# Performance work log

Hardware: AMD Instinct MI355X
Metric: run time of the kernel (lower is better)

The kernel has to match this reference:

```python
"""Hybrid post-norm (DeepNorm) decoder layer with adaLN conditioning.

Sub-layer 1 (token mixing): differential attention (NoPE, causal) and a chunkwise mLSTM
matrix memory run in parallel on the same adaLN-modulated input. Each branch is projected
to D_MODEL, the branches are merged by per-channel sigmoid gates, and a single output
projection follows.
Sub-layer 2 (channel mixing): PEER product-key retrieval over N_KEYS^2 single-neuron experts.
Each sub-layer: h = LN(x)*(1+scale)+shift ; x <- LN_affine(ALPHA*x + gate*sublayer(h)).

Inputs:  x (BATCH, SEQ, D_MODEL), c (BATCH, D_MODEL), plus the parameters in setup_inputs().
Output:  (BATCH, SEQ, D_MODEL)
"""
import math
import jax, jax.numpy as jnp
from jax import lax
import numpy as np

D_MODEL = 1024
BATCH = 32
SEQ = 2048
DEPTH = 1

DA_HEADS = 8
DA_DK = 64
DA_DV = 2 * DA_DK
Q_BLOCK = 128
ML_HEADS = 4
ML_DK = 128
ML_DV = 256
ML_CHUNK = 128
CONV_K = 4
PEER_HEADS = 8
PEER_TOPK = 16
N_KEYS = 128
N_EXPERTS = N_KEYS * N_KEYS
PEER_DKEY = 128
PEER_CHUNK = 128

DA_QK_W = DA_HEADS * 2 * DA_DK
DA_V_W = DA_HEADS * DA_DV
ML_QK_W = ML_HEADS * ML_DK
ML_V_W = ML_HEADS * ML_DV
IN_SIZES = (DA_QK_W, DA_QK_W, DA_V_W, ML_QK_W, ML_QK_W, ML_V_W, ML_V_W,
            ML_HEADS, ML_HEADS, D_MODEL, D_MODEL)
IN_W = sum(IN_SIZES)

ALPHA = (2 * DEPTH) ** 0.25
BETA = (8 * DEPTH) ** -0.25
LN_EPS = 1e-5


def _split_cols(z, sizes):
    idx = np.cumsum(np.array(sizes))[:-1].tolist()
    return jnp.split(z, idx, axis=-1)


def _layer_norm(x):
    xf = x.astype(jnp.float32)
    mu = jnp.mean(xf, axis=-1, keepdims=True)
    var = jnp.mean(jnp.square(xf - mu), axis=-1, keepdims=True)
    return ((xf - mu) * lax.rsqrt(var + LN_EPS)).astype(x.dtype)


def _rms_norm(x, g):
    xf = x.astype(jnp.float32)
    y = xf * lax.rsqrt(jnp.mean(jnp.square(xf), axis=-1, keepdims=True) + LN_EPS)
    return y * g.astype(jnp.float32)


def _causal_depthwise_conv(x, w, b):
    C = x.shape[-1]
    y = lax.conv_general_dilated(x, w[:, None, :].astype(x.dtype), window_strides=(1,),
                                 padding=[(CONV_K - 1, 0)],
                                 dimension_numbers=('NWC', 'WIO', 'NWC'),
                                 feature_group_count=C)
    return y + b


def _diff_attention(q, k, v, lam, subln_g, lambda_init):
    dtype = v.dtype
    q = jnp.transpose(q, (0, 2, 3, 1, 4))
    k = jnp.transpose(k, (0, 2, 3, 1, 4))
    v = jnp.transpose(v, (0, 2, 1, 3)).astype(jnp.float32)
    S = q.shape[3]
    lamf = lam.astype(jnp.float32)
    lam_val = (jnp.exp(jnp.sum(lamf[0] * lamf[1])) - jnp.exp(jnp.sum(lamf[2] * lamf[3]))
               + lambda_init)
    scale = DA_DK ** -0.5
    outs = []
    for blk in range(S // Q_BLOCK):
        q0 = blk * Q_BLOCK
        kend = q0 + Q_BLOCK
        qb = q[:, :, :, q0:kend]
        kb = k[:, :, :, :kend]
        s = jnp.einsum('bhmqd,bhmkd->bhmqk', qb, kb).astype(jnp.float32) * scale
        mask = jnp.arange(kend)[None, :] <= (q0 + jnp.arange(Q_BLOCK))[:, None]
        p = jax.nn.softmax(jnp.where(mask, s, -jnp.inf), axis=-1)
        a = p[:, :, 0] - lam_val * p[:, :, 1]
        outs.append(jnp.einsum('bhqk,bhkd->bhqd', a, v[:, :, :kend]))
    o = jnp.concatenate(outs, axis=2)
    o = _rms_norm(o, subln_g) * (1.0 - lambda_init)
    B = o.shape[0]
    return jnp.transpose(o, (0, 2, 1, 3)).reshape(B, S, DA_HEADS * DA_DV).astype(dtype)


def _mlstm(q, k, v, i_pre, f_pre, norm_g):
    dtype = v.dtype
    B, S, H, _ = q.shape
    L = ML_CHUNK
    NC = S // L
    q = q.astype(jnp.float32)
    k = k.astype(jnp.float32) * (ML_DK ** -0.5)
    v = v.astype(jnp.float32)
    ig = i_pre.astype(jnp.float32)
    lf = jax.nn.log_sigmoid(f_pre.astype(jnp.float32))

    def to_chunks(t):
        return jnp.transpose(t.reshape(B, NC, L, H, t.shape[-1]), (1, 0, 3, 2, 4))

    def g_chunks(t):
        return jnp.transpose(t.reshape(B, NC, L, H), (1, 0, 3, 2))

    causal = jnp.tril(jnp.ones((L, L), dtype=bool))

    def step(carry, inp):
        C, n, m = carry
        qc, kc, vc, ic, fc = inp
        b = jnp.cumsum(fc, axis=-1)
        Dm = b[..., :, None] - b[..., None, :] + ic[..., None, :]
        Dm = jnp.where(causal, Dm, -jnp.inf)
        m_inter = b + m[..., None]
        m_t = jnp.maximum(m_inter, jnp.max(Dm, axis=-1))
        W = jnp.exp(Dm - m_t[..., None])
        P = W * jnp.einsum('bhtd,bhsd->bhts', qc, kc)
        inter = jnp.exp(m_inter - m_t)
        num = (jnp.einsum('bhts,bhsv->bhtv', P, vc)
               + inter[..., None] * jnp.einsum('bhvd,bhtd->bhtv', C, qc))
        nq = jnp.sum(P, axis=-1) + inter * jnp.einsum('bhd,bhtd->bht', n, qc)
        h = num / jnp.maximum(jnp.abs(nq), jnp.exp(-m_t))[..., None]
        m_new = m_t[..., -1]
        decay = jnp.exp(b[..., -1] + m - m_new)
        w_s = jnp.exp(b[..., -1:] - b + ic - m_new[..., None])
        C_new = decay[..., None, None] * C + jnp.einsum('bhsv,bhsd->bhvd', vc * w_s[..., None], kc)
        n_new = decay[..., None] * n + jnp.einsum('bhs,bhsd->bhd', w_s, kc)
        return (C_new, n_new, m_new), h

    init = (jnp.zeros((B, H, ML_DV, ML_DK), jnp.float32),
            jnp.zeros((B, H, ML_DK), jnp.float32),
            jnp.zeros((B, H), jnp.float32))
    _, hs = lax.scan(step, init, (to_chunks(q), to_chunks(k), to_chunks(v), g_chunks(ig), g_chunks(lf)))
    h = jnp.transpose(hs, (1, 0, 3, 2, 4)).reshape(B, S, H, ML_DV)
    h = _rms_norm(h, norm_g.reshape(H, ML_DV))
    return h.reshape(B, S, H * ML_DV).astype(dtype)


def _peer(h, w_q, sub_keys, u_tab, v_tab):
    B, S, D = h.shape
    T = B * S
    ht = h.reshape(T, D)
    q = (ht @ w_q).reshape(T, PEER_HEADS, 2, PEER_DKEY // 2)
    s = jnp.einsum('thpd,pnd->thpn', q, sub_keys).astype(jnp.float32)
    sv, si = lax.top_k(s, PEER_TOPK)
    cand = (sv[:, :, 0, :, None] + sv[:, :, 1, None, :]).reshape(T, PEER_HEADS, PEER_TOPK * PEER_TOPK)
    cv, ci = lax.top_k(cand, PEER_TOPK)
    i1 = jnp.take_along_axis(si[:, :, 0], ci // PEER_TOPK, axis=-1)
    i2 = jnp.take_along_axis(si[:, :, 1], ci % PEER_TOPK, axis=-1)
    eidx = i1 * N_KEYS + i2
    g = jax.nn.softmax(cv, axis=-1)
    nch = T // PEER_CHUNK

    def expert_block(args):
        hc, ec, gc = args
        uc = u_tab[ec]
        act = jax.nn.gelu(jnp.einsum('cd,chkd->chk', hc, uc), approximate=False)
        vc = v_tab[ec]
        return jnp.einsum('chk,chkd->cd', (gc * act).astype(hc.dtype), vc)

    out = lax.map(expert_block, (ht.reshape(nch, PEER_CHUNK, D),
                                 eidx.reshape(nch, PEER_CHUNK, PEER_HEADS, PEER_TOPK),
                                 g.reshape(nch, PEER_CHUNK, PEER_HEADS, PEER_TOPK)))
    return out.reshape(B, S, D)


def setup_inputs(seed: int = 0) -> dict:
    key = jax.random.key(seed)
    ks = jax.random.split(key, 26)
    f32 = jnp.float32
    nrm = lambda k, shape, s: jax.random.normal(k, shape, f32) * s
    gain = lambda k, shape: 1.0 + 0.02 * jax.random.normal(k, shape, f32)
    b_if = jnp.stack([0.1 * jax.random.normal(ks[4], (DEPTH, ML_HEADS), f32),
                      jnp.linspace(3.0, 6.0, ML_HEADS, dtype=f32)[None, :]
                      + 0.1 * jax.random.normal(ks[5], (DEPTH, ML_HEADS), f32)], axis=1)
    return {
        "x": nrm(ks[0], (BATCH, SEQ, D_MODEL), 1.0),
        "c": nrm(ks[1], (BATCH, D_MODEL), 1.0),
        "w_ada": nrm(ks[2], (DEPTH, D_MODEL, 6 * D_MODEL), 0.5 * D_MODEL ** -0.5),
        "b_ada": nrm(ks[3], (DEPTH, 6 * D_MODEL), 0.02),
        "w_in": nrm(ks[6], (DEPTH, D_MODEL, IN_W), D_MODEL ** -0.5),
        "b_if": b_if,
        "conv_w": nrm(ks[7], (DEPTH, CONV_K, 2 * ML_QK_W), CONV_K ** -0.5),
        "conv_b": nrm(ks[8], (DEPTH, 2 * ML_QK_W), 0.02),
        "da_lambda": nrm(ks[9], (DEPTH, 4, DA_DK), 0.1),
        "da_subln_g": gain(ks[10], (DEPTH, DA_DV)),
        "ml_norm_g": gain(ks[11], (DEPTH, ML_V_W)),
        "w_br_attn": nrm(ks[12], (DEPTH, DA_V_W, D_MODEL), BETA * DA_V_W ** -0.5),
        "w_br_mlstm": nrm(ks[13], (DEPTH, ML_V_W, D_MODEL), BETA * ML_V_W ** -0.5),
        "w_out": nrm(ks[14], (DEPTH, D_MODEL, D_MODEL), BETA * D_MODEL ** -0.5),
        "ln1_g": gain(ks[15], (DEPTH, D_MODEL)),
        "ln1_b": nrm(ks[16], (DEPTH, D_MODEL), 0.02),
        "peer_wq": nrm(ks[17], (DEPTH, D_MODEL, PEER_HEADS * PEER_DKEY), D_MODEL ** -0.5),
        "peer_keys": nrm(ks[18], (DEPTH, 2, N_KEYS, PEER_DKEY // 2), (PEER_DKEY // 2) ** -0.5),
        "peer_u": nrm(ks[19], (DEPTH, N_EXPERTS, D_MODEL), D_MODEL ** -0.5),
        "peer_v": nrm(ks[20], (DEPTH, N_EXPERTS, D_MODEL), BETA * PEER_HEADS ** -0.5),
        "ln2_g": gain(ks[21], (DEPTH, D_MODEL)),
        "ln2_b": nrm(ks[22], (DEPTH, D_MODEL), 0.02),
    }


def reference(x, c, w_ada, b_ada, w_in, b_if, conv_w, conv_b, da_lambda, da_subln_g,
              ml_norm_g, w_br_attn, w_br_mlstm, w_out, ln1_g, ln1_b, peer_wq, peer_keys,
              peer_u, peer_v, ln2_g, ln2_b):
    B, S, D = x.shape
    for l in range(DEPTH):
        mod = jax.nn.silu(c) @ w_ada[l] + b_ada[l]
        sh1, sc1, gt1, sh2, sc2, gt2 = jnp.split(mod[:, None, :], 6, axis=-1)

        h = _layer_norm(x) * (1.0 + sc1) + sh1
        z = h @ w_in[l]
        (da_q, da_k, da_v, ml_q, ml_k, ml_v, ml_o, ml_i, ml_f,
         g_attn, g_ml) = _split_cols(z, IN_SIZES)
        qk = jax.nn.silu(_causal_depthwise_conv(jnp.concatenate([ml_q, ml_k], axis=-1),
                                                conv_w[l], conv_b[l]))
        ml_q, ml_k = jnp.split(qk, 2, axis=-1)
        lambda_init = 0.8 - 0.6 * math.exp(-0.3 * l)
        ya = _diff_attention(da_q.reshape(B, S, DA_HEADS, 2, DA_DK),
                             da_k.reshape(B, S, DA_HEADS, 2, DA_DK),
                             da_v.reshape(B, S, DA_HEADS, DA_DV),
                             da_lambda[l], da_subln_g[l], lambda_init)
        ym = _mlstm(ml_q.reshape(B, S, ML_HEADS, ML_DK),
                    ml_k.reshape(B, S, ML_HEADS, ML_DK),
                    ml_v.reshape(B, S, ML_HEADS, ML_DV),
                    ml_i + b_if[l, 0], ml_f + b_if[l, 1], ml_norm_g[l])
        ym = ym * jax.nn.sigmoid(ml_o)
        y = (jax.nn.sigmoid(g_attn) * (ya @ w_br_attn[l])
             + jax.nn.sigmoid(g_ml) * (ym @ w_br_mlstm[l]))
        x = _layer_norm(ALPHA * x + gt1 * (y @ w_out[l])) * ln1_g[l] + ln1_b[l]

        h = _layer_norm(x) * (1.0 + sc2) + sh2
        yf = _peer(h, peer_wq[l], peer_keys[l], peer_u[l], peer_v[l])
        x = _layer_norm(ALPHA * x + gt2 * yf) * ln2_g[l] + ln2_b[l]
    return x
```

## Files before the change

kernel.hip:

```cpp
#include <hip/hip_runtime.h>
#include <hip/hip_bf16.h>
#include <cstdio>
#include <cstdint>
#include <cmath>

#define LAS __attribute__((address_space(3)))
#define GAS __attribute__((address_space(1)))
typedef unsigned short bf16_t;
typedef short bf16x8 __attribute__((ext_vector_type(8)));
typedef short s16x4 __attribute__((ext_vector_type(4)));
typedef float f32x2 __attribute__((ext_vector_type(2)));
typedef float f32x4 __attribute__((ext_vector_type(4)));
typedef float f32x16 __attribute__((ext_vector_type(16)));
typedef unsigned u32x2 __attribute__((ext_vector_type(2)));
typedef unsigned u32x4 __attribute__((ext_vector_type(4)));
typedef __bf16 bf16x2_t __attribute__((ext_vector_type(2)));
#define DI __device__ __forceinline__

constexpr int BATCH = 32, SEQ = 2048, DM = 1024, TOK = BATCH * SEQ;
constexpr int NZ = 6144;
constexpr int ZC_Q = 0, ZC_K = 1024, ZC_V = 2048, ZC_MQ = 3072, ZC_MK = 3584, ZC_MV = 4096, ZC_MO = 5120;
constexpr int NGATE = 2048;
constexpr int NIN = 8192;
constexpr int IN_W = 8200;
// ... 546 lines not shown
#pragma unroll
            for (int r = 0; r < 16; ++r) acc[ti][r] *= *(const LAS float*)(lds + ib + 4 * (32 * ti + (r & 3) + 8 * (r >> 2))); }
        { MLS_LV;
#pragma unroll
          for (int jj = 0; jj < 2; ++jj) { const int j = st_j0 + jj;
#pragma unroll
            for (int g4 = 0; g4 < 4; ++g4) *(LAS u32x2*)(lds + QI + 8192 * st_i + rowb + 8 * hi + ((64u * j + 16u * g4) ^ f16)) = pp[jj][g4]; } }
        { int tq = tid; OPAQUE(tq);
#pragma unroll
        for (int i = 0; i < 4; ++i) { const int idx = tq + 512 * i, row = idx >> 4, ch = idx & 15; LAS u32x4* p = (LAS u32x4*)(lds + KI + off_b(row, ch)); const u32x4 raw = *p; const float w = sc[F_W + row];
            u32x4 o; o.x = pk2(bf_lo(raw.x) * w, bf_hi(raw.x) * w); o.y = pk2(bf_lo(raw.y) * w, bf_hi(raw.y) * w); o.z = pk2(bf_lo(raw.z) * w, bf_hi(raw.z) * w); o.w = pk2(bf_lo(raw.w) * w, bf_hi(raw.w) * w); *p = o; } }
        __syncthreads();
        { const float decay = sc[F_MISC + 0];
#pragma unroll
          for (int dt = 0; dt < 4; ++dt)
#pragma unroll
            for (int r = 0; r < 16; ++r) CT[dt][r] *= decay; }
#pragma unroll
        for (int ks = 0; ks < 8; ++ks) {
            MLS_LV;
            const unsigned tbv0 = VI + img * 32768 + tr_base(L_, 0) + ((64u * vc) ^ q64), tbv1 = VI + img * 32768 + tr_base(L_, 1) + ((64u * vc) ^ q64);
            const unsigned tbk0 = KI + tr_base(L_, 0), tbk1 = KI + tr_base(L_, 1);
            const bf16x8 bv = cat8(tr_read(lds + tbv0 + 4096 * ks), tr_read(lds + tbv1 + 4096 * ks));
            const unsigned xo = QI + rowb + ((32u * ks) ^ ((16u * hi) ^ f16));
#pragma unroll
            for (int ti = 0; ti < 4; ++ti) if (ks < 2 * (ti + 1)) { const bf16x8 a = *(const LAS bf16x8*)(lds + xo + 8192 * ti); acc[ti] = MFMA32(a, bv, acc[ti]); }
#pragma unroll
            for (int dt = 0; dt < 4; ++dt) { const unsigned cx = (64u * dt) ^ q64; const bf16x8 a = cat8(tr_read(lds + tbk0 + 4096 * ks + cx), tr_read(lds + tbk1 + 4096 * ks + cx)); CT[dt] = MFMA32(a, bv, CT[dt]); }
            __builtin_amdgcn_sched_barrier(0);
        }
        { int tq = tid; OPAQUE(tq); const int t = tq & 127, part = tq >> 7; float d = 0.f;
#pragma unroll
          for (int cc = 0; cc < 4; ++cc) { const u32x4 raw = *(const LAS u32x4*)(lds + QI + off_b(t, 4 * part + cc));
              d += (bf_lo(raw.x) + bf_hi(raw.x)) + (bf_lo(raw.y) + bf_hi(raw.y)) + (bf_lo(raw.z) + bf_hi(raw.z)) + (bf_lo(raw.w) + bf_hi(raw.w)); }
          sc[F_NQ1P + part * 128 + t] = d;
          float nn = 0.f;
          for (int s = 32 * part; s < 32 * part + 32; ++s) nn += bf2f(*(const LAS bf16_t*)(lds + KI + off_b(s, t >> 3) + (t & 7) * 2));
          sc[F_NP + part * 128 + t] = nn;
          if (tid == 0) sc[F_MISC + 1] = sc[F_MISC + 0]; }
        __syncthreads();
        if (tid < 128) { const float nq1 = (sc[F_NQ1P + tid] + sc[F_NQ1P + 128 + tid]) + (sc[F_NQ1P + 256 + tid] + sc[F_NQ1P + 384 + tid]);
            const float nq2 = (sc[F_NQ2P + tid] + sc[F_NQ2P + 128 + tid]) + (sc[F_NQ2P + 256 + tid] + sc[F_NQ2P + 384 + tid]);
            sc[F_DEN + tid] = 1.0f / fmaxf(fabsf(nq1 + sc[F_INTER + tid] * nq2), sc[F_EMT + tid]); }
        __syncthreads();
        u32x4 oraw[8];
        { int tq = tid; OPAQUE(tq);
#pragma unroll
          for (int i = 0; i < 8; ++i) { const int idx = tq + 512 * i, row = idx >> 5, ch = idx & 31; oraw[i] = *(const u32x4*)(Z + (t0 + row) * NZ + hd * 256 + ch * 8 + ZC_MO); } }
        { MLS_LV; const unsigned db = SC + 4 * F_DEN + 16 * hi, hb = VI + 2048 * hi + (32 * wid + r32) * 2;
#pragma unroll
          for (int ti = 0; ti < 4; ++ti)
#pragma unroll
            for (int r = 0; r < 16; ++r) { const int tt = 32 * ti + (r & 3) + 8 * (r >> 2); const float x = acc[ti][r] * *(const LAS float*)(lds + db + 4 * tt);
                *(LAS bf16_t*)(lds + hb + 512 * tt) = (bf16_t)(pk2(x, 0.f) & 0xffffu); } }
        __syncthreads();
        { const int cn = c + 1 < 16 ? c + 1 : 15; MLS_PREFETCH(cn); }
        { int tq = tid; OPAQUE(tq);
          const f32x4 g0 = *(const f32x4*)(norm_g + hd * 256 + (tq & 31) * 8), g1 = *(const f32x4*)(norm_g + hd * 256 + (tq & 31) * 8 + 4);
#pragma unroll
          for (int i = 0; i < 8; ++i) { const int idx = tq + 512 * i, row = idx >> 5, ch = idx & 31;
            const u32x4 hraw = *(const LAS u32x4*)(lds + VI + row * 512 + ch * 16);
            const float h0 = bf_lo(hraw.x), h1 = bf_hi(hraw.x), h2 = bf_lo(hraw.y), h3 = bf_hi(hraw.y), h4 = bf_lo(hraw.z), h5 = bf_hi(hraw.z), h6 = bf_lo(hraw.w), h7 = bf_hi(hraw.w);
            float ssq = (h0 * h0 + h1 * h1) + (h2 * h2 + h3 * h3) + (h4 * h4 + h5 * h5) + (h6 * h6 + h7 * h7);
            ssq += __shfl_xor(ssq, 1); ssq += __shfl_xor(ssq, 2); ssq += __shfl_xor(ssq, 4); ssq += __shfl_xor(ssq, 8); ssq += __shfl_xor(ssq, 16);
            const float rstd = rsqrtf(ssq * (1.0f / 256.0f) + LN_EPS);
            bf16_t* gp = Z + (t0 + row) * NZ + hd * 256 + ch * 8;
            u32x4 o;
            o.x = pk2(h0 * rstd * g0[0] * sigmoidf_(bf_lo(oraw[i].x)), h1 * rstd * g0[1] * sigmoidf_(bf_hi(oraw[i].x)));
            o.y = pk2(h2 * rstd * g0[2] * sigmoidf_(bf_lo(oraw[i].y)), h3 * rstd * g0[3] * sigmoidf_(bf_hi(oraw[i].y)));
            o.z = pk2(h4 * rstd * g1[0] * sigmoidf_(bf_lo(oraw[i].z)), h5 * rstd * g1[1] * sigmoidf_(bf_hi(oraw[i].z)));
            o.w = pk2(h6 * rstd * g1[2] * sigmoidf_(bf_lo(oraw[i].w)), h7 * rstd * g1[3] * sigmoidf_(bf_hi(oraw[i].w)));
            if (!DRY || o.x == 0x12345678u) *(u32x4*)(gp + ZC_MV) = o; } }
    }
    __syncthreads();
}
#undef MLS_LV
#undef MLS_PREFETCH
}
namespace peer {
constexpr int KROW = 144;
constexpr int L_KEYS = 0, L_IDX = 2 * 128 * KROW, LDS_BYTES = L_IDX + 512 * 32;
DI unsigned ordf(float f) { const unsigned u = __float_as_uint(f); return u ^ ((unsigned)((int)u >> 31) | 0x80000000u); }
DI float deord(unsigned k) { return __uint_as_float(k ^ ((~(unsigned)((int)k >> 31)) | 0x80000000u)); }
DI void ins16(unsigned (&L)[16], unsigned v) {
#pragma unroll
    for (int j = 0; j < 16; ++j) { const unsigned t = L[j] > v ? L[j] : v; v = L[j] > v ? v : L[j]; L[j] = t; }
}
DI float gelu_erf(float x) { return 0.5f * x * (1.0f + erff(x * 0.7071067811865476f)); }

DI void stage_keys(LAS unsigned char* lds, const float* keys) {
    for (int i = threadIdx.x; i < 2 * 128 * 8; i += 512) { const int row = i >> 3, ch = i & 7; const float* s = keys + row * 64 + ch * 8;
        const f32x4 a = *(const f32x4*)s, b = *(const f32x4*)(s + 4);
        u32x4 w; w.x = pk2(a[0], a[1]); w.y = pk2(a[2], a[3]); w.z = pk2(b[0], b[1]); w.w = pk2(b[2], b[3]);
        *(LAS u32x4*)(lds + L_KEYS + row * KROW + ch * 16) = w; }
}

DI void select_tile(LAS unsigned char* lds, const bf16_t* QP, int tok0, bf16_t* SELE, float* SELG) {
    int tid_o = threadIdx.x; OPAQUE(tid_o); const int tid = tid_o, lane = tid & 63, r32 = lane & 31, hi = lane >> 5; const int wid = __builtin_amdgcn_readfirstlane(tid >> 6);
    unsigned LA[16], LB[16];
#pragma unroll
    for (int p = 0; p < 2; ++p) {
        unsigned L[16];
#pragma unroll
        for (int i = 0; i < 16; ++i) L[i] = 0u;
        bf16x8 qf[4];
        { const bf16_t* qp = QP + (size_t)(tok0 + r32) * DM + wid * 128 + p * 64 + 8 * hi;
#pragma unroll
          for (int s = 0; s < 4; ++s) qf[s] = *(const bf16x8*)(qp + 16 * s); }
#pragma unroll
        for (int nt = 0; nt < 4; ++nt) {
            f32x16 acc;
#pragma unroll
            for (int r = 0; r < 16; ++r) acc[r] = 0.f;
#pragma unroll
            for (int s = 0; s < 4; ++s) { const bf16x8 a = *(const LAS bf16x8*)(lds + L_KEYS + (p * 128 + 32 * nt + r32) * KROW + (2 * s + hi) * 16); acc = MFMA32(a, qf[s], acc); }
#pragma unroll
            for (int r = 0; r < 16; ++r) ins16(L, (ordf(acc[r]) & ~0x7Fu) | (unsigned)(32 * nt + crow(r, hi)));
        }
        unsigned O[16];
#pragma unroll
        for (int i = 0; i < 16; ++i) O[i] = L[i];
#pragma unroll
        for (int i = 0; i < 16; ++i) ins16(L, (unsigned)__shfl_xor((int)O[i], 32));
#pragma unroll
        for (int i = 0; i < 16; ++i) { if (p == 0) LA[i] = L[i]; else LB[i] = L[i]; }
    }
    unsigned CL[16];
#pragma unroll
    for (int i = 0; i < 16; ++i) CL[i] = 0u;
#pragma unroll
    for (int i = 0; i < 16; ++i) {
        const float sa = deord(LA[i] & ~0x7Fu);
#pragma unroll
        for (int j = 0; j < 16; ++j) if ((i + 1) * (j + 1) <= 16) { const float sb = deord(LB[j] & ~0x7Fu); ins16(CL, (ordf(sa + sb) & ~0xFFu) | (unsigned)(i * 16 + j)); }
    }
    LAS unsigned char* itab = lds + L_IDX + tid * 32;
    { u32x4 wa, wb;
#pragma unroll
      for (int q = 0; q < 4; ++q) { wa[q] = (LA[4 * q] & 0x7Fu) | ((LA[4 * q + 1] & 0x7Fu) << 8) | ((LA[4 * q + 2] & 0x7Fu) << 16) | ((LA[4 * q + 3] & 0x7Fu) << 24);
                                    wb[q] = (LB[4 * q] & 0x7Fu) | ((LB[4 * q + 1] & 0x7Fu) << 8) | ((LB[4 * q + 2] & 0x7Fu) << 16) | ((LB[4 * q + 3] & 0x7Fu) << 24); }
      *(LAS u32x4*)itab = wa; *(LAS u32x4*)(itab + 16) = wb; }
    const float mx = deord(CL[0] & ~0xFFu);
    float ev[16], sum = 0.f;
#pragma unroll
    for (int k = 0; k < 16; ++k) { ev[k] = __expf(deord(CL[k] & ~0xFFu) - mx); sum += ev[k]; }
    const float inv = 1.0f / sum;
    bf16_t* se = SELE + (size_t)(tok0 + r32) * 128 + wid * 16;
    float* sg = SELG + (size_t)(tok0 + r32) * 128 + wid * 16;
#pragma unroll
    for (int k = 0; k < 16; ++k) if ((k >> 3) == hi) { const unsigned code = CL[k] & 0xFFu; const unsigned n1 = itab[code >> 4], n2 = itab[16 + (code & 15u)];
        se[k] = (bf16_t)(n1 * 128u + n2); sg[k] = ev[k] * inv; }
}

DI void u_phase_tile(LAS unsigned char* lds, int tile, int x, const bf16_t* SELE, const unsigned char* H2Q, const unsigned char* U8S, float* PART) {
    int tid_o = threadIdx.x; OPAQUE(tid_o); const int tid = tid_o, lane = tid & 63, j = lane >> 3, c = lane & 7; const int wid = __builtin_amdgcn_readfirstlane(tid >> 6);
    *(LAS u32x4*)(lds + tid * 16) = *(const u32x4*)(SELE + (size_t)tile * 32 * 128 + tid * 8);
    __syncthreads();
    const unsigned char* Us = U8S + (size_t)x * NEXP * 128 + 16 * c;
#pragma unroll 1
    for (int jt = 0; jt < 4; ++jt) {
        const int tk = wid * 4 + jt; const size_t t = (size_t)tile * 32 + tk;
        const u32x4 hq = *(const u32x4*)(H2Q + t * DM + 128 * x + 16 * c);
        const LAS bf16_t* se = (const LAS bf16_t*)lds + tk * 128 + j;
        u32x4 ur[16];
#pragma unroll
        for (int g = 0; g < 16; ++g) { const unsigned e = se[8 * g]; ur[g] = *(const u32x4*)(Us + (size_t)e * 128); }
        float keep0 = 0.f, keep1 = 0.f;
#pragma unroll
        for (int g = 0; g < 16; ++g) {
            int d = __builtin_amdgcn_sdot4((int)ur[g].x, (int)hq.x, 0, false); d = __builtin_amdgcn_sdot4((int)ur[g].y, (int)hq.y, d, false);
            d = __builtin_amdgcn_sdot4((int)ur[g].z, (int)hq.z, d, false); d = __builtin_amdgcn_sdot4((int)ur[g].w, (int)hq.w, d, false);
            d += __shfl_xor(d, 1); d += __shfl_xor(d, 2); d += __shfl_xor(d, 4);
            if ((g & 7) == c) { if (g < 8) keep0 = (float)d; else keep1 = (float)d; }
        }
        float* pp = PART + t * 1024 + x * 128 + 8 * c + j;
        pp[0] = keep0; pp[64] = keep1;
    }
}
DI void red_tokens4(size_t t0, const float* __restrict__ PART, const bf16_t* __restrict__ SELE, const float* __restrict__ SELG, const float* __restrict__ SU, const float* __restrict__ SV,
                    const float* __restrict__ SH, float* __restrict__ COEF, float* __restrict__ CS) {
    const int lane = threadIdx.x & 63;
    float s[4][2], g[4][2], su[4][2], sv[4][2], sh[4];
#pragma unroll
    for (int q = 0; q < 4; ++q) { const size_t t = t0 + q; sh[q] = SH[t];
#pragma unroll
        for (int h = 0; h < 2; ++h) { const int k = lane + 64 * h; const unsigned e = SELE[t * 128 + k]; g[q][h] = SELG[t * 128 + k]; su[q][h] = SU[e]; sv[q][h] = SV[e];
            float a = 0.f;
#pragma unroll
            for (int xx = 0; xx < 8; ++xx) a += PART[t * 1024 + xx * 128 + k];
            s[q][h] = a; } }
#pragma unroll
    for (int q = 0; q < 4; ++q) { const size_t t = t0 + q; float cs = 0.f;
#pragma unroll
        for (int h = 0; h < 2; ++h) { const float cf = g[q][h] * gelu_erf(s[q][h] * su[q][h] * sh[q]) * sv[q][h]; COEF[t * 128 + lane + 64 * h] = cf; cs += cf; }
        cs = wave_sum(cs);
        if (lane == 0) CS[t] = cs; }
}
DI void v_phase_tile(LAS unsigned char* lds, int tile, int x, const bf16_t* SELE, const float* COEF, const float* CS, const unsigned char* V8S, float* YF) {
    int tid_o = threadIdx.x; OPAQUE(tid_o); const int tid = tid_o, lane = tid & 63, j = lane >> 3, c = lane & 7; const int wid = __builtin_amdgcn_readfirstlane(tid >> 6);
    *(LAS u32x4*)(lds + tid * 16) = *(const u32x4*)(SELE + (size_t)tile * 32 * 128 + tid * 8);
    *(LAS u32x4*)(lds + 8192 + tid * 16) = *(const u32x4*)(COEF + (size_t)tile * 32 * 128 + tid * 4);
    *(LAS u32x4*)(lds + 16384 + tid * 16) = *(const u32x4*)(COEF + (size_t)tile * 32 * 128 + 2048 + tid * 4);
    __syncthreads();
    const unsigned char* Vs = V8S + (size_t)x * NEXP * 128 + 16 * c;
#pragma unroll 1
    for (int jt = 0; jt < 4; ++jt) {
        const int tk = wid * 4 + jt; const size_t t = (size_t)tile * 32 + tk;
        const LAS bf16_t* se = (const LAS bf16_t*)lds + tk * 128 + j;
        const LAS float* cf = (const LAS float*)(lds + 8192) + tk * 128 + j;
        u32x4 vr[16];
#pragma unroll
        for (int g = 0; g < 16; ++g) { const unsigned e = se[8 * g]; vr[g] = *(const u32x4*)(Vs + (size_t)e * 128); }
        float acc[16];
#pragma unroll
        for (int i = 0; i < 16; ++i) acc[i] = 0.f;
#pragma unroll
        for (int g = 0; g < 16; ++g) { const float co = cf[8 * g];
#pragma unroll
            for (int i = 0; i < 4; ++i) { const unsigned u = vr[g][i];
                acc[4 * i] += co * (float)(u & 0xffu); acc[4 * i + 1] += co * (float)((u >> 8) & 0xffu); acc[4 * i + 2] += co * (float)((u >> 16) & 0xffu); acc[4 * i + 3] += co * (float)(u >> 24); } }
#pragma unroll
        for (int i = 0; i < 16; ++i) { acc[i] += __shfl_xor(acc[i], 8); acc[i] += __shfl_xor(acc[i], 16); acc[i] += __shfl_xor(acc[i], 32); }
        if (j == 0) { const float off = 128.0f * CS[t]; float* yp = YF + t * DM + 128 * x + 16 * c;
#pragma unroll
            for (int i = 0; i < 4; ++i) { f32x4 o; o[0] = acc[4 * i] - off; o[1] = acc[4 * i + 1] - off; o[2] = acc[4 * i + 2] - off; o[3] = acc[4 * i + 3] - off; *(f32x4*)(yp + 4 * i) = o; } }
    }
}
DI void final_rows2(size_t m0, size_t m1, float* YFOUT, const float* __restrict__ X1, const float* __restrict__ MOD, const float* __restrict__ ln_g, const float* __restrict__ ln_b) {
    const int lane = threadIdx.x & 63;
    f32x4 v[2][4];
#pragma unroll
    for (int r = 0; r < 2; ++r) { const size_t m = r ? m1 : m0; const int b = (int)(m / SEQ);
        const f32x4* yr = (const f32x4*)(YFOUT + m * DM) + lane; const f32x4* xr = (const f32x4*)(X1 + m * DM) + lane; const f32x4* gt = (const f32x4*)(MOD + (size_t)b * MODW + 5 * DM) + lane;
#pragma unroll
        for (int q = 0; q < 4; ++q) v[r][q] = xr[64 * q] * ALPHA_RES + gt[64 * q] * yr[64 * q]; }
#pragma unroll
    for (int r = 0; r < 2; ++r) { const size_t m = r ? m1 : m0; float s = 0.f;
#pragma unroll
        for (int q = 0; q < 4; ++q) s += (v[r][q].x + v[r][q].y) + (v[r][q].z + v[r][q].w);
        const float mean = wave_sum(s) * (1.f / DM); float s2 = 0.f;
#pragma unroll
        for (int q = 0; q < 4; ++q) { v[r][q] = v[r][q] - mean; s2 += (v[r][q].x * v[r][q].x + v[r][q].y * v[r][q].y) + (v[r][q].z * v[r][q].z + v[r][q].w * v[r][q].w); }
        const float rstd = rsqrtf(wave_sum(s2) * (1.f / DM) + LN_EPS);
        f32x4* op = (f32x4*)(YFOUT + m * DM) + lane;
#pragma unroll
        for (int q = 0; q < 4; ++q) op[64 * q] = v[r][q] * rstd * ((const f32x4*)ln_g)[lane + 64 * q] + ((const f32x4*)ln_b)[lane + 64 * q]; }
}
}
constexpr int NWAVES = 8;
#ifndef MK_N_LAUNCHES
#define MK_N_LAUNCHES 1
#endif
constexpr int N_PHASES = 14;
constexpr int RING_BYTES = 147456;
constexpr int MISC_OFF = RING_BYTES;
constexpr int LDS_BYTES = RING_BYTES + 4096;
static_assert(pg8::STAGE_BYTES <= RING_BYTES && datt::LDS_BYTES <= RING_BYTES && mls::LDS_BYTES <= RING_BYTES && peer::LDS_BYTES <= RING_BYTES, "LDS map");

typedef GAS unsigned gu32;
#define RLX_AGENT __ATOMIC_RELAXED, __HIP_MEMORY_SCOPE_AGENT
#define LDS_WAIT() asm volatile("s_waitcnt lgkmcnt(0)" ::: "memory")

#define XB_TMO      128
#define XB_XCNT(j)  (256  + 64 * (j))
#define XB_XSUB(j)  (1280 + 64 * (j))
#define XB_XGEN(j)  (2304 + 64 * (j))
#define XB_TOP      3328
#define XB_TOPGEN   3392
#define XCD_BAR_WORDS 3456
#define XB_SPIN_CAP (1u << 22)
DI unsigned xb_ld(unsigned* p)              { return __hip_atomic_load(p, __ATOMIC_RELAXED, __HIP_MEMORY_SCOPE_AGENT); }
DI unsigned xb_add(unsigned* p, unsigned v) { return __hip_atomic_fetch_add(p, v, __ATOMIC_RELAXED, __HIP_MEMORY_SCOPE_AGENT); }
DI unsigned xb_xcc_id() { return (unsigned)__builtin_amdgcn_s_getreg((3 << 11) | 20) & 0xFu; }
#define XB_SPIN(cond, bar) do { unsigned _sp = 0; while (cond) { __builtin_amdgcn_s_sleep(1); \
    if ((++_sp & 255u) == 0u) { if (xb_ld(&(bar)[XB_TMO])) break; if (_sp > XB_SPIN_CAP) { atomicAdd(&(bar)[XB_TMO], 1u); break; } } } } while (0)
struct XcdBarrier { unsigned* bar; unsigned x; volatile LAS unsigned* st; };
DI XcdBarrier xcd_barrier_post(unsigned* bar, volatile LAS unsigned* st) {
    XcdBarrier b; b.bar = bar; b.x = xb_xcc_id(); b.st = st;
    if (threadIdx.x == 0) st[2] = xb_add(&bar[XB_XCNT(b.x)], 1u);
    return b;
}
DI void xcd_barrier_complete(unsigned* bar, unsigned x, unsigned& nloc, unsigned& nx) {
    const unsigned G = gridDim.x * gridDim.y * gridDim.z;
    unsigned sum, cnt, mine, sp = 0u;
    for (;;) {
        sum = 0u; cnt = 0u; mine = 0u;
#pragma unroll
        for (unsigned j = 0; j < 16; ++j) { const unsigned c = xb_ld(&bar[XB_XCNT(j)]); sum += c; cnt += (c > 0u) ? 1u : 0u; mine = (j == x) ? c : mine; }
        if (sum == G) break;
        __builtin_amdgcn_s_sleep(1);
        if ((++sp & 255u) == 0u) { if (xb_ld(&bar[XB_TMO])) break; if (sp > XB_SPIN_CAP) { atomicAdd(&bar[XB_TMO], 1u); break; } }
    }
    nloc = mine > 0u ? mine : 1u; nx = cnt > 0u ? cnt : 1u;
}
DI void xcd_barrier(const XcdBarrier& b) {
    asm volatile("s_waitcnt vmcnt(0)" ::: "memory");
    __syncthreads();
    if (threadIdx.x == 0) {
        unsigned* bar = b.bar;
        __builtin_amdgcn_s_waitcnt(0);
        unsigned nloc = b.st[0], nx = b.st[1];
        if (nloc == 0u) { xcd_barrier_complete(bar, b.x, nloc, nx); b.st[0] = nloc; b.st[1] = nx; }
        const unsigned old = xb_add(&bar[XB_XSUB(b.x)], 1u);
        const unsigned gen = old / nloc;
        if (old + 1u == (gen + 1u) * nloc) {
            __builtin_amdgcn_fence(__ATOMIC_RELEASE, "agent");
            asm volatile("s_waitcnt vmcnt(0)" ::: "memory");
            const unsigned og = xb_add(&bar[XB_TOP], 1u);
// ... 65 lines not shown
        const f32x4* rr = (const f32x4*)(Rp + (size_t)m * DM) + lane; const f32x4* sh = (const f32x4*)(MODp + (size_t)b * MODW + 3 * DM) + lane; const f32x4* sc = (const f32x4*)(MODp + (size_t)b * MODW + 4 * DM) + lane;
#pragma unroll
        for (int j = 0; j < 4; ++j) { v[r][j] = rr[64 * j]; scv[r][j] = sc[64 * j]; shv[r][j] = sh[64 * j]; } }
#pragma unroll
    for (int r = 0; r < 2; ++r) { const int m = r ? m1 : m0; float s = 0.f;
#pragma unroll
        for (int j = 0; j < 4; ++j) s += (v[r][j].x + v[r][j].y) + (v[r][j].z + v[r][j].w);
        float mean = wave_sum(s) * (1.f / DM); float s2 = 0.f;
#pragma unroll
        for (int j = 0; j < 4; ++j) { v[r][j] = v[r][j] - mean; s2 += (v[r][j].x * v[r][j].x + v[r][j].y * v[r][j].y) + (v[r][j].z * v[r][j].z + v[r][j].w * v[r][j].w); }
        float rstd = rsqrtf(wave_sum(s2) * (1.f / DM) + LN_EPS);
        f32x4* xo = (f32x4*)(X1p + (size_t)m * DM) + lane; s = 0.f;
#pragma unroll
        for (int j = 0; j < 4; ++j) { v[r][j] = v[r][j] * rstd * ((const f32x4*)g1)[lane + 64 * j] + ((const f32x4*)b1)[lane + 64 * j]; xo[64 * j] = v[r][j]; s += (v[r][j].x + v[r][j].y) + (v[r][j].z + v[r][j].w); }
        mean = wave_sum(s) * (1.f / DM); s2 = 0.f;
#pragma unroll
        for (int j = 0; j < 4; ++j) { v[r][j] = v[r][j] - mean; s2 += (v[r][j].x * v[r][j].x + v[r][j].y * v[r][j].y) + (v[r][j].z * v[r][j].z + v[r][j].w * v[r][j].w); }
        rstd = rsqrtf(wave_sum(s2) * (1.f / DM) + LN_EPS);
        unsigned long long* o8 = (unsigned long long*)(H2p + (size_t)m * DM) + lane;
        float amax = 0.f;
#pragma unroll
        for (int j = 0; j < 4; ++j) { const f32x4 hh = v[r][j] * rstd * (scv[r][j] + 1.0f) + shv[r][j]; o8[64 * j] = (unsigned long long)pk2(hh.x, hh.y) | ((unsigned long long)pk2(hh.z, hh.w) << 32);
            v[r][j] = hh; amax = fmaxf(amax, fmaxf(fmaxf(fabsf(hh.x), fabsf(hh.y)), fmaxf(fabsf(hh.z), fabsf(hh.w)))); }
#pragma unroll
        for (int o = 1; o < 64; o <<= 1) amax = fmaxf(amax, __shfl_xor(amax, o));
        const float qinv = amax > 0.f ? 127.0f / amax : 0.f;
        unsigned* q4 = (unsigned*)(H2Qp + (size_t)m * DM) + lane;
#pragma unroll
        for (int j = 0; j < 4; ++j) { const int q0 = (int)rintf(v[r][j].x * qinv), q1 = (int)rintf(v[r][j].y * qinv), q2 = (int)rintf(v[r][j].z * qinv), q3 = (int)rintf(v[r][j].w * qinv);
            q4[64 * j] = (unsigned)(q0 & 255) | ((unsigned)(q1 & 255) << 8) | ((unsigned)(q2 & 255) << 16) | ((unsigned)(q3 & 255) << 24); }
        if (lane == 0) SHp[m] = amax * (1.0f / 127.0f); }
}

struct Args { const float* in[22]; float* out; unsigned char* ws; int ph_lo, ph_hi; };

__global__ void __launch_bounds__(NWAVES * 64, 2) mega_fwd(Args args) {
    extern __shared__ __attribute__((aligned(16))) unsigned char lds_raw[];
    LAS unsigned char* lds = (LAS unsigned char*)lds_raw;
    volatile LAS unsigned* MISC = (volatile LAS unsigned*)(lds + MISC_OFF);
    const int tid = threadIdx.x, lane = tid & 63, wave = __builtin_amdgcn_readfirstlane(tid >> 6);
    const int G = gridDim.x; const int bx = blockIdx.x; const int vcu = (G % 8 == 0) ? (bx % 8) * (G / 8) + bx / 8 : bx;
    const int gw = vcu * NWAVES + wave, NGW = G * NWAVES;
#define ws (args.ws)
#define ctl ((unsigned*)(ws + WS_CTL))
#define x_in (args.in[0])
#define cvec (args.in[1])
#define w_ada (args.in[2])
#define b_ada (args.in[3])
#define w_in (args.in[4])
#define b_if (args.in[5])
#define conv_w (args.in[6])
#define conv_b (args.in[7])
#define da_lambda (args.in[8])
#define da_subln_g (args.in[9])
#define ml_norm_g (args.in[10])
#define w_br_attn (args.in[11])
#define w_br_mlstm (args.in[12])
#define w_out (args.in[13])
#define ln1_g (args.in[14])
#define ln1_b (args.in[15])
#define peer_wq (args.in[16])
#define peer_keys (args.in[17])
#define peer_u (args.in[18])
#define peer_v (args.in[19])
#define ln2_g (args.in[20])
#define ln2_b (args.in[21])
#define MOD ((float*)(ws + WS_MOD))
#define GIF ((float*)(ws + WS_GIF))
#define WIN ((bf16_t*)(ws + WS_WIN))
#define WA ((bf16_t*)(ws + WS_WA))
#define WM ((bf16_t*)(ws + WS_WM))
#define WOUT ((bf16_t*)(ws + WS_WOUT))
#define WQ ((bf16_t*)(ws + WS_WQ))
#define UT8 ((unsigned char*)(ws + WS_U))
#define VT8 ((unsigned char*)(ws + WS_V))
#define SUS ((float*)(ws + WS_SU))
#define SVS ((float*)(ws + WS_SV))
#define SHS ((float*)(ws + WS_SH))
#define CSS ((float*)(ws + WS_CS))
#define H2Q ((unsigned char*)(ws + WS_H2Q))
#define SELE ((bf16_t*)(ws + WS_SELE))
#define SELG ((float*)(ws + WS_SELG))
#define PART ((float*)(ws + WS_PART))
#define COEF ((float*)(ws + WS_COEF))
#define H1 ((bf16_t*)(ws + WS_H1))
#define Z ((bf16_t*)(ws + WS_Z))
#define R ((float*)(ws + WS_R))
#define X1 ((float*)(ws + WS_X1))
#define H2 ((bf16_t*)(ws + WS_H2))
#define QP ((bf16_t*)(ws + WS_QP))
#define GATES ((bf16_t*)args.out)

    for (int u = tid; u < (LDS_BYTES - MISC_OFF) / 4; u += NWAVES * 64) MISC[u] = 0u;
    __syncthreads();
    XcdBarrier bar; bar.bar = ctl + CW_BAR; bar.x = 0; bar.st = nullptr;
    if (MK_N_LAUNCHES != N_PHASES) bar = xcd_barrier_post(ctl + CW_BAR, MISC + 8);
    const int lo = args.ph_lo, hi = args.ph_hi;
#ifndef PH_MASK
#define PH_MASK 0x3fff
#endif
#define IN(k) (((PH_MASK >> (k)) & 1) && lo <= (k) && (k) < hi)
#define SEAM(k) do { if (IN(k) && IN((k) + 1)) xcd_barrier(bar); } while (0)

    if (IN(0)) {
        for (int it = gw; it < 96 * 8; it += NGW) {
            const int cb = it % 96, ks = it / 96, col = 64 * cb + lane;
            float acc[32];
#pragma unroll
            for (int b = 0; b < 32; ++b) acc[b] = 0.f;
            for (int k = 128 * ks; k < 128 * ks + 128; ++k) { const float w = w_ada[(size_t)k * MODW + col];
#pragma unroll
                for (int b = 0; b < 32; ++b) acc[b] += siluf_(cvec[b * DM + k]) * w; }
            const float bias = (ks == 0) ? b_ada[col] : 0.f;
#pragma unroll
            for (int b = 0; b < 32; ++b) atomicAdd(MOD + b * MODW + col, acc[b] + bias);
        }
        LAS float* scr = (LAS float*)(lds + wave * 16384);
        for (int it = gw; it < 4096 + 4 * 512; it += NGW) {
            if (it < 4096) { const int kb = it / 256, nb = it % 256, n0 = 32 * nb; p0_transpose_item(w_in, IN_W, n0 < NZ ? n0 : n0 + 8, WIN, DM, n0, kb, n0 < 1024 ? QSCALE : 1.0f, scr, lane); }
            else { const int r = it - 4096, wsel = r / 512, q = r % 512, kb = q / 32, nb = q % 32;
                const float* src = wsel == 0 ? w_br_attn : wsel == 1 ? w_br_mlstm : wsel == 2 ? w_out : peer_wq; bf16_t* dst = wsel == 0 ? WA : wsel == 1 ? WM : wsel == 2 ? WOUT : WQ;
                p0_transpose_item(src, DM, 32 * nb, dst, DM, 32 * nb, kb, 1.0f, scr, lane); }
        }
        for (int row = gw; row < 2 * NEXP; row += NGW) {
            const bool second = row >= NEXP; const int e = second ? row - NEXP : row;
            const float* s = (second ? peer_v : peer_u) + (size_t)e * DM + 16 * lane;
            f32x4 a[4]; float amax = 0.f;
#pragma unroll
            for (int j = 0; j < 4; ++j) { a[j] = *(const f32x4*)(s + 4 * j); amax = fmaxf(amax, fmaxf(fmaxf(fabsf(a[j].x), fabsf(a[j].y)), fmaxf(fabsf(a[j].z), fabsf(a[j].w)))); }
#pragma unroll
            for (int o = 1; o < 64; o <<= 1) amax = fmaxf(amax, __shfl_xor(amax, o));
            const float inv = amax > 0.f ? 127.0f / amax : 0.f; const int bias = second ? 128 : 0;
            u32x4 w;
#pragma unroll
            for (int j = 0; j < 4; ++j) { const int q0 = (int)rintf(a[j].x * inv) + bias, q1 = (int)rintf(a[j].y * inv) + bias, q2 = (int)rintf(a[j].z * inv) + bias, q3 = (int)rintf(a[j].w * inv) + bias;
                w[j] = (unsigned)(q0 & 255) | ((unsigned)(q1 & 255) << 8) | ((unsigned)(q2 & 255) << 16) | ((unsigned)(q3 & 255) << 24); }
            *(u32x4*)((second ? VT8 : UT8) + (size_t)(lane >> 3) * NEXP * 128 + (size_t)e * 128 + (lane & 7) * 16) = w;
            if (lane == 0) (second ? SVS : SUS)[e] = amax * (1.0f / 127.0f);
        }
    }
    SEAM(0);
    if (IN(1)) {
        LAS float* wif = (LAS float*)lds;
        for (int i = tid; i < 8192; i += 512) { const int k = i >> 3, j = i & 7; wif[j * 1024 + k] = w_in[(size_t)k * IN_W + NZ + j]; }
        __syncthreads();
        for (int m = gw; m < TOK; m += 2 * NGW) p1_rows2(m, m + NGW, lane, x_in, MOD, H1, GIF, b_if, wif);
    }
    SEAM(1);
#ifndef DUP2
#define DUP2 0
#endif
#ifndef DUP23
#define DUP23 0
#endif
#define P2_BODY if (IN(2)) { pg8::Gemm g{H1, WIN, TOK, NIN, DM, DM, DM}; pg8::StaticOrder S; S.init(TOK, NIN, G, bx); pg8::EpiZ E{Z, GATES}; \
        pg8::gemm_phase<pg8::EpiZ, pg8::StaticOrder, true, true>(lds, g, S, E); }
#define P3_BODY(QOFF) if (IN(3)) { unsigned* qhead = ctl + CW_QUEUE + (QOFF); \
        for (;;) { __syncthreads(); if (tid == 0) MISC[0] = __hip_atomic_fetch_add(qhead, 1u, RLX_AGENT); __syncthreads(); \
            const int id = (int)MISC[0]; if (id >= 128 + 2048) break; \
            if (id < 128) mls::mlstm_unit<false>(lds, Z, GIF, conv_w, conv_b, ml_norm_g, id >> 2, id & 3); \
            else { const int idx = id - 128, qb = 7 - idx / 256, bh = idx % 256; datt::attn_unit<false>(lds, Z, da_lambda, da_subln_g, bh >> 3, bh & 7, qb); } } }
#define P3A_DRY(QOFF) if (IN(3)) { unsigned* qhead = ctl + CW_QUEUE + (QOFF); \
        for (;;) { __syncthreads(); if (tid == 0) MISC[0] = __hip_atomic_fetch_add(qhead, 1u, RLX_AGENT); __syncthreads(); \
            const int id = (int)MISC[0]; if (id >= 2048) break; \
            { const int idx = id, qb = 7 - idx / 256, bh = idx % 256; datt::attn_unit<true>(lds, Z, da_lambda, da_subln_g, bh >> 3, bh & 7, qb); } } }
#define P3M_DRY(QOFF) if (IN(3)) { unsigned* qhead = ctl + CW_QUEUE + (QOFF); \
        for (;;) { __syncthreads(); if (tid == 0) MISC[0] = __hip_atomic_fetch_add(qhead, 1u, RLX_AGENT); __syncthreads(); \
            const int id = (int)MISC[0]; if (id >= 128) break; \
            mls::mlstm_unit<true>(lds, Z, GIF, conv_w, conv_b, ml_norm_g, id >> 2, id & 3); } }
#ifndef DRY3A
#define DRY3A 0
#endif
#ifndef DRY3M
#define DRY3M 0
#endif
    P2_BODY
#if DUP2
    SEAM(2);
    P2_BODY
#endif
    SEAM(2);
#if DRY3A
    P3A_DRY(128)
    if (IN(3)) xcd_barrier(bar);
#endif
#if DRY3M
    P3M_DRY(192)
    if (IN(3)) xcd_barrier(bar);
#endif
    P3_BODY(0)
    SEAM(3);
#if DUP23
    P2_BODY
    SEAM(2);
    P3_BODY(64)
    SEAM(3);
#endif
    if (IN(4)) {
        pg8::Gemm g{Z + ZC_Q, WA, TOK, DM, DM, NZ, DM}; pg8::StaticOrder S; S.init(TOK, DM, G, bx);
        pg8::EpiGate<true> E{GATES, H1};
        pg8::gemm_phase<pg8::EpiGate<true>, pg8::StaticOrder, true, true>(lds, g, S, E);
    }
    SEAM(4);
    if (IN(5)) {
        pg8::Gemm g{Z + ZC_MV, WM, TOK, DM, DM, NZ, DM}; pg8::StaticOrder S; S.init(TOK, DM, G, bx);
        pg8::EpiGate<false> E{GATES + DM, H1};
        pg8::gemm_phase<pg8::EpiGate<false>, pg8::StaticOrder, true, true>(lds, g, S, E);
    }
    SEAM(5);
    if (IN(6)) {
        pg8::Gemm g{H1, WOUT, TOK, DM, DM, DM, DM}; pg8::StaticOrder S; S.init(TOK, DM, G, bx);
        pg8::EpiR E{x_in, MOD, R};
        pg8::gemm_phase<pg8::EpiR, pg8::StaticOrder, true, true>(lds, g, S, E);
    }
    SEAM(6);
// ... 113 lines not shown
```

Measured before the change: 5.408 ms.

## Use bitonic sort/merge for PEER top-k and int8 coefficients with sdot4 in V phase

Replaces the per-element insertion into a sorted top-16 list with bitonic sorting networks: each 16-score tile is sorted and then merged, including the cross-lane merge and the product-key candidate combination. The PEER V phase now quantizes each token's expert coefficients to signed int8 with a per-token scale and stores V experts as signed int8 instead of offset-biased uint8. The accumulation then runs as integer sdot4 after byte permutes, in place of scalar float multiply-adds. This cuts ALU work in selection and accumulation and halves the coefficient traffic, at the cost of extra quantization error on the coefficients.

```diff
diff --git a/kernel.hip b/kernel.hip
--- a/kernel.hip
+++ b/kernel.hip
@@ -652,9 +652,22 @@
 constexpr int L_KEYS = 0, L_IDX = 2 * 128 * KROW, LDS_BYTES = L_IDX + 512 * 32;
 DI unsigned ordf(float f) { const unsigned u = __float_as_uint(f); return u ^ ((unsigned)((int)u >> 31) | 0x80000000u); }
 DI float deord(unsigned k) { return __uint_as_float(k ^ ((~(unsigned)((int)k >> 31)) | 0x80000000u)); }
-DI void ins16(unsigned (&L)[16], unsigned v) {
-#pragma unroll
-    for (int j = 0; j < 16; ++j) { const unsigned t = L[j] > v ? L[j] : v; v = L[j] > v ? v : L[j]; L[j] = t; }
+#define PEER_CE(a, b) do { const unsigned hi_ = (a) > (b) ? (a) : (b), lo_ = (a) > (b) ? (b) : (a); (a) = hi_; (b) = lo_; } while (0)
+DI void sort16_desc(unsigned (&a)[16]) {
+#pragma unroll
+    for (int k = 2; k <= 16; k <<= 1)
+#pragma unroll
+        for (int j = k >> 1; j >= 1; j >>= 1)
+#pragma unroll
+            for (int i = 0; i < 16; ++i) { const int l = i ^ j; if (l > i) { if (k == 16 || (i & k) == 0) PEER_CE(a[i], a[l]); else PEER_CE(a[l], a[i]); } }
+}
+DI void merge16(unsigned (&a)[16], const unsigned (&b)[16]) {
+#pragma unroll
+    for (int i = 0; i < 16; ++i) a[i] = a[i] > b[15 - i] ? a[i] : b[15 - i];
+#pragma unroll
+    for (int j = 8; j >= 1; j >>= 1)
+#pragma unroll
+        for (int i = 0; i < 16; ++i) { const int l = i ^ j; if (l > i) PEER_CE(a[i], a[l]); }
 }
 DI float gelu_erf(float x) { return 0.5f * x * (1.0f + erff(x * 0.7071067811865476f)); }
 
@@ -670,13 +683,11 @@
     unsigned LA[16], LB[16];
 #pragma unroll
     for (int p = 0; p < 2; ++p) {
-        unsigned L[16];
-#pragma unroll
-        for (int i = 0; i < 16; ++i) L[i] = 0u;
         bf16x8 qf[4];
         { const bf16_t* qp = QP + (size_t)(tok0 + r32) * DM + wid * 128 + p * 64 + 8 * hi;
 #pragma unroll
           for (int s = 0; s < 4; ++s) qf[s] = *(const bf16x8*)(qp + 16 * s); }
+        unsigned L[16], M[16];
 #pragma unroll
         for (int nt = 0; nt < 4; ++nt) {
             f32x16 acc;
@@ -684,25 +695,43 @@
             for (int r = 0; r < 16; ++r) acc[r] = 0.f;
 #pragma unroll
             for (int s = 0; s < 4; ++s) { const bf16x8 a = *(const LAS bf16x8*)(lds + L_KEYS + (p * 128 + 32 * nt + r32) * KROW + (2 * s + hi) * 16); acc = MFMA32(a, qf[s], acc); }
-#pragma unroll
-            for (int r = 0; r < 16; ++r) ins16(L, (ordf(acc[r]) & ~0x7Fu) | (unsigned)(32 * nt + crow(r, hi)));
+            unsigned T[16];
+#pragma unroll
+            for (int r = 0; r < 16; ++r) T[r] = (ordf(acc[r]) & ~0x7Fu) | (unsigned)(32 * nt + crow(r, hi));
+            sort16_desc(T);
+            if (nt == 0) {
+#pragma unroll
+                for (int i = 0; i < 16; ++i) L[i] = T[i]; }
+            else if (nt == 1) merge16(L, T);
+            else if (nt == 2) {
+#pragma unroll
+                for (int i = 0; i < 16; ++i) M[i] = T[i]; }
+            else { merge16(M, T); merge16(L, M); }
         }
         unsigned O[16];
 #pragma unroll
-        for (int i = 0; i < 16; ++i) O[i] = L[i];
-#pragma unroll
-        for (int i = 0; i < 16; ++i) ins16(L, (unsigned)__shfl_xor((int)O[i], 32));
+        for (int i = 0; i < 16; ++i) O[i] = (unsigned)__shfl_xor((int)L[i], 32);
+        merge16(L, O);
 #pragma unroll
         for (int i = 0; i < 16; ++i) { if (p == 0) LA[i] = L[i]; else LB[i] = L[i]; }
     }
-    unsigned CL[16];
-#pragma unroll
-    for (int i = 0; i < 16; ++i) CL[i] = 0u;
-#pragma unroll
-    for (int i = 0; i < 16; ++i) {
-        const float sa = deord(LA[i] & ~0x7Fu);
-#pragma unroll
-        for (int j = 0; j < 16; ++j) if ((i + 1) * (j + 1) <= 16) { const float sb = deord(LB[j] & ~0x7Fu); ins16(CL, (ordf(sa + sb) & ~0xFFu) | (unsigned)(i * 16 + j)); }
+    unsigned CL[16], CM[16];
+    {
+        unsigned C4[4][16]; int n = 0;
+#pragma unroll
+        for (int g = 0; g < 4; ++g)
+#pragma unroll
+            for (int i = 0; i < 16; ++i) C4[g][i] = 0u;
+#pragma unroll
+        for (int i = 0; i < 16; ++i) {
+            const float sa = deord(LA[i] & ~0x7Fu);
+#pragma unroll
+            for (int j = 0; j < 16; ++j) if ((i + 1) * (j + 1) <= 16) { const float sb = deord(LB[j] & ~0x7Fu); C4[n >> 4][n & 15] = (ordf(sa + sb) & ~0xFFu) | (unsigned)(i * 16 + j); ++n; }
+        }
+        sort16_desc(C4[0]); sort16_desc(C4[1]); sort16_desc(C4[2]); sort16_desc(C4[3]);
+#pragma unroll
+        for (int i = 0; i < 16; ++i) { CL[i] = C4[0][i]; CM[i] = C4[2][i]; }
+        merge16(CL, C4[1]); merge16(CM, C4[3]); merge16(CL, CM);
     }
     LAS unsigned char* itab = lds + L_IDX + tid * 32;
     { u32x4 wa, wb;
@@ -748,7 +777,7 @@
     }
 }
 DI void red_tokens4(size_t t0, const float* __restrict__ PART, const bf16_t* __restrict__ SELE, const float* __restrict__ SELG, const float* __restrict__ SU, const float* __restrict__ SV,
-                    const float* __restrict__ SH, float* __restrict__ COEF, float* __restrict__ CS) {
+                    const float* __restrict__ SH, signed char* __restrict__ COEFQ, float* __restrict__ CS) {
     const int lane = threadIdx.x & 63;
     float s[4][2], g[4][2], su[4][2], sv[4][2], sh[4];
 #pragma unroll
@@ -760,40 +789,48 @@
             for (int xx = 0; xx < 8; ++xx) a += PART[t * 1024 + xx * 128 + k];
             s[q][h] = a; } }
 #pragma unroll
-    for (int q = 0; q < 4; ++q) { const size_t t = t0 + q; float cs = 0.f;
-#pragma unroll
-        for (int h = 0; h < 2; ++h) { const float cf = g[q][h] * gelu_erf(s[q][h] * su[q][h] * sh[q]) * sv[q][h]; COEF[t * 128 + lane + 64 * h] = cf; cs += cf; }
-        cs = wave_sum(cs);
-        if (lane == 0) CS[t] = cs; }
-}
-DI void v_phase_tile(LAS unsigned char* lds, int tile, int x, const bf16_t* SELE, const float* COEF, const float* CS, const unsigned char* V8S, float* YF) {
+    for (int q = 0; q < 4; ++q) { const size_t t = t0 + q;
+        const float c0 = g[q][0] * gelu_erf(s[q][0] * su[q][0] * sh[q]) * sv[q][0], c1 = g[q][1] * gelu_erf(s[q][1] * su[q][1] * sh[q]) * sv[q][1];
+        float cm = fmaxf(fabsf(c0), fabsf(c1));
+#pragma unroll
+        for (int o = 1; o < 64; o <<= 1) cm = fmaxf(cm, __shfl_xor(cm, o));
+        const float inv = cm > 0.f ? 127.0f / cm : 0.f;
+        signed char* cq = COEFQ + t * 128 + (lane & 7) * 16 + (lane >> 3);
+        cq[0] = (signed char)(int)rintf(c0 * inv); cq[8] = (signed char)(int)rintf(c1 * inv);
+        if (lane == 0) CS[t] = cm * (1.0f / 127.0f); }
+}
+DI unsigned bperm(unsigned hi, unsigned lo, unsigned sel) { return __builtin_amdgcn_perm(hi, lo, sel); }
+DI void v_phase_tile(LAS unsigned char* lds, int tile, int x, const bf16_t* SELE, const signed char* COEFQ, const float* CS, const unsigned char* V8S, float* YF) {
     int tid_o = threadIdx.x; OPAQUE(tid_o); const int tid = tid_o, lane = tid & 63, j = lane >> 3, c = lane & 7; const int wid = __builtin_amdgcn_readfirstlane(tid >> 6);
     *(LAS u32x4*)(lds + tid * 16) = *(const u32x4*)(SELE + (size_t)tile * 32 * 128 + tid * 8);
-    *(LAS u32x4*)(lds + 8192 + tid * 16) = *(const u32x4*)(COEF + (size_t)tile * 32 * 128 + tid * 4);
-    *(LAS u32x4*)(lds + 16384 + tid * 16) = *(const u32x4*)(COEF + (size_t)tile * 32 * 128 + 2048 + tid * 4);
+    if (tid < 256) *(LAS u32x4*)(lds + 8192 + tid * 16) = *(const u32x4*)(COEFQ + (size_t)tile * 32 * 128 + tid * 16);
     __syncthreads();
     const unsigned char* Vs = V8S + (size_t)x * NEXP * 128 + 16 * c;
 #pragma unroll 1
     for (int jt = 0; jt < 4; ++jt) {
         const int tk = wid * 4 + jt; const size_t t = (size_t)tile * 32 + tk;
         const LAS bf16_t* se = (const LAS bf16_t*)lds + tk * 128 + j;
-        const LAS float* cf = (const LAS float*)(lds + 8192) + tk * 128 + j;
+        const LAS unsigned* cqp = (const LAS unsigned*)(lds + 8192 + tk * 128 + j * 16);
         u32x4 vr[16];
 #pragma unroll
         for (int g = 0; g < 16; ++g) { const unsigned e = se[8 * g]; vr[g] = *(const u32x4*)(Vs + (size_t)e * 128); }
-        float acc[16];
-#pragma unroll
-        for (int i = 0; i < 16; ++i) acc[i] = 0.f;
-#pragma unroll
-        for (int g = 0; g < 16; ++g) { const float co = cf[8 * g];
-#pragma unroll
-            for (int i = 0; i < 4; ++i) { const unsigned u = vr[g][i];
-                acc[4 * i] += co * (float)(u & 0xffu); acc[4 * i + 1] += co * (float)((u >> 8) & 0xffu); acc[4 * i + 2] += co * (float)((u >> 16) & 0xffu); acc[4 * i + 3] += co * (float)(u >> 24); } }
+        int acc[16];
+#pragma unroll
+        for (int i = 0; i < 16; ++i) acc[i] = 0;
+#pragma unroll
+        for (int qd = 0; qd < 4; ++qd) { const int cp = (int)cqp[qd];
+#pragma unroll
+            for (int i = 0; i < 4; ++i) { const unsigned w0 = vr[4 * qd][i], w1 = vr[4 * qd + 1][i], w2 = vr[4 * qd + 2][i], w3 = vr[4 * qd + 3][i];
+                const unsigned t0 = bperm(w1, w0, 0x05010400u), t1 = bperm(w1, w0, 0x07030602u), t2 = bperm(w3, w2, 0x05010400u), t3 = bperm(w3, w2, 0x07030602u);
+                acc[4 * i] = __builtin_amdgcn_sdot4((int)bperm(t2, t0, 0x05040100u), cp, acc[4 * i], false);
+                acc[4 * i + 1] = __builtin_amdgcn_sdot4((int)bperm(t2, t0, 0x07060302u), cp, acc[4 * i + 1], false);
+                acc[4 * i + 2] = __builtin_amdgcn_sdot4((int)bperm(t3, t1, 0x05040100u), cp, acc[4 * i + 2], false);
+                acc[4 * i + 3] = __builtin_amdgcn_sdot4((int)bperm(t3, t1, 0x07060302u), cp, acc[4 * i + 3], false); } }
 #pragma unroll
         for (int i = 0; i < 16; ++i) { acc[i] += __shfl_xor(acc[i], 8); acc[i] += __shfl_xor(acc[i], 16); acc[i] += __shfl_xor(acc[i], 32); }
-        if (j == 0) { const float off = 128.0f * CS[t]; float* yp = YF + t * DM + 128 * x + 16 * c;
-#pragma unroll
-            for (int i = 0; i < 4; ++i) { f32x4 o; o[0] = acc[4 * i] - off; o[1] = acc[4 * i + 1] - off; o[2] = acc[4 * i + 2] - off; o[3] = acc[4 * i + 3] - off; *(f32x4*)(yp + 4 * i) = o; } }
+        if (j == 0) { const float sc = CS[t]; float* yp = YF + t * DM + 128 * x + 16 * c;
+#pragma unroll
+            for (int i = 0; i < 4; ++i) { f32x4 o; o[0] = (float)acc[4 * i] * sc; o[1] = (float)acc[4 * i + 1] * sc; o[2] = (float)acc[4 * i + 2] * sc; o[3] = (float)acc[4 * i + 3] * sc; *(f32x4*)(yp + 4 * i) = o; } }
     }
 }
 DI void final_rows2(size_t m0, size_t m1, float* YFOUT, const float* __restrict__ X1, const float* __restrict__ MOD, const float* __restrict__ ln_g, const float* __restrict__ ln_b) {
@@ -1025,7 +1062,7 @@
 #define SELE ((bf16_t*)(ws + WS_SELE))
 #define SELG ((float*)(ws + WS_SELG))
 #define PART ((float*)(ws + WS_PART))
-#define COEF ((float*)(ws + WS_COEF))
+#define COEF ((signed char*)(ws + WS_COEF))
 #define H1 ((bf16_t*)(ws + WS_H1))
 #define Z ((bf16_t*)(ws + WS_Z))
 #define R ((float*)(ws + WS_R))
@@ -1073,7 +1110,7 @@
             for (int j = 0; j < 4; ++j) { a[j] = *(const f32x4*)(s + 4 * j); amax = fmaxf(amax, fmaxf(fmaxf(fabsf(a[j].x), fabsf(a[j].y)), fmaxf(fabsf(a[j].z), fabsf(a[j].w)))); }
 #pragma unroll
             for (int o = 1; o < 64; o <<= 1) amax = fmaxf(amax, __shfl_xor(amax, o));
-            const float inv = amax > 0.f ? 127.0f / amax : 0.f; const int bias = second ? 128 : 0;
+            const float inv = amax > 0.f ? 127.0f / amax : 0.f; const int bias = 0;
             u32x4 w;
 #pragma unroll
             for (int j = 0; j < 4; ++j) { const int q0 = (int)rintf(a[j].x * inv) + bias, q1 = (int)rintf(a[j].y * inv) + bias, q2 = (int)rintf(a[j].z * inv) + bias, q3 = (int)rintf(a[j].w * inv) + bias;
```

Result: faster. 5.116 ms (-5.4%).
